# Performance work log

Hardware: AMD Instinct MI355X
Metric: run time of the kernel (lower is better)

## Reference

```python
"""One layer of a bidirectional hybrid encoder trunk (Hymba-style parallel head groups).

Layer (pre-RMSNorm everywhere, shared residual stream):
  x = x + 1/2 * SwiGLU_1(RMSNorm(x))                      # macaron first half-step FFN
  h = RMSNorm(x); P = h @ W_in                            # ONE combined projection
  P -> [A: q,k,v for 8 dilated-attention heads | B: q,k,v for 8 differential heads]
  A: QK-norm + partial rotary, LongNet mixture of dilated sliding windows
     (128,1),(512,4),(2048,16), centred, keys gathered by stride,
     per-pattern outputs combined by their softmax denominators
  B: QK-norm + partial rotary, differential attention softmax(Q1K1) - lam*softmax(Q2K2)
  per-head output RMS norms, concat over head groups, ONE output projection W_out
  x = x + mix
  x = x + 1/2 * SwiGLU_2(RMSNorm(x))                      # macaron second half-step FFN

Input x: (BATCH, SEQ, D_MODEL) float32. Output: (BATCH, SEQ, D_MODEL).
"""
import jax, jax.numpy as jnp
from jax import lax
import numpy as np

D_MODEL = 2048
BATCH = 2
SEQ = 4096
DEPTH = 1

HEAD_DIM = 128
MIX_WIDTH = D_MODEL
A_WIDTH = MIX_WIDTH // 2
B_WIDTH = MIX_WIDTH - A_WIDTH
A_HEADS = A_WIDTH // HEAD_DIM
B_SUB_DIM = HEAD_DIM // 2
B_HEADS = B_WIDTH // (2 * B_SUB_DIM)
B_VDIM = 2 * B_SUB_DIM
IN_WIDTH = 3 * A_WIDTH + 3 * B_WIDTH
D_FF = 5632
ROPE_THETA = 500000.0
ROPE_FRACTION = 4
DILATED_PATTERNS = ((128, 1), (512, 4), (2048, 16))
Q_BLOCK = 128
EPS = 1e-6


def rms_norm(x, g):
    x32 = x.astype(jnp.float32)
    y = x32 * lax.rsqrt(jnp.mean(x32 * x32, axis=-1, keepdims=True) + EPS)
    return (y * g.astype(jnp.float32)).astype(x.dtype)


def swiglu_ffn(x, g, w_in, w_out):
    h = rms_norm(x, g)
    gate, up = jnp.split(h @ w_in, 2, axis=-1)
    return (jax.nn.silu(gate) * up) @ w_out


def partial_rope(x):
    S, hd = x.shape[1], x.shape[-1]
    rd = hd // ROPE_FRACTION
    half = rd // 2
    inv = ROPE_THETA ** (-jnp.arange(0, rd, 2, dtype=jnp.float32) / rd)
    ang = jnp.arange(S, dtype=jnp.float32)[:, None] * inv[None, :]
    bshape = (S,) + (1,) * (x.ndim - 3) + (half,)
    cos = jnp.cos(ang).reshape(bshape).astype(x.dtype)
    sin = jnp.sin(ang).reshape(bshape).astype(x.dtype)
    x1, x2, xp = x[..., :half], x[..., half:rd], x[..., rd:]
    return jnp.concatenate([x1 * cos - x2 * sin, x2 * cos + x1 * sin, xp], axis=-1)


def dilated_offsets():
    offs = []
    for window, dil in DILATED_PATTERNS:
        half = window // (2 * dil)
        offs.append(dil * jnp.arange(-half, half + 1, dtype=jnp.int32))
    return offs


def dilated_mixture_attention(q, k, v):
    B, H, S, hd = q.shape
    scale = hd ** -0.5
    offsets = dilated_offsets()

    def block(i):
        start = i * Q_BLOCK
        qb = lax.dynamic_slice_in_dim(q, start, Q_BLOCK, axis=2)
        pos = start + jnp.arange(Q_BLOCK, dtype=jnp.int32)
        outs, lses = [], []
        for offs in offsets:
            kpos = pos[:, None] + offs[None, :]
            valid = (kpos >= 0) & (kpos < S)
            idx = jnp.clip(kpos, 0, S - 1)
            kg = k[:, :, idx]
            vg = v[:, :, idx]
            s = jnp.einsum('bhqd,bhqkd->bhqk', qb, kg).astype(jnp.float32) * scale
            s = jnp.where(valid[None, None], s, -jnp.inf)
            lse = jax.nn.logsumexp(s, axis=-1)
            p = jnp.exp(s - lse[..., None])
            outs.append(jnp.einsum('bhqk,bhqkd->bhqd', p.astype(v.dtype), vg))
            lses.append(lse)
        o = jnp.stack(outs, axis=3)
        w = jax.nn.softmax(jnp.stack(lses, axis=-1), axis=-1)
        return jnp.einsum('bhqg,bhqgd->bhqd', w.astype(v.dtype), o)

    out = lax.map(block, jnp.arange(S // Q_BLOCK))
    return out.transpose(1, 2, 0, 3, 4).reshape(B, H, S, hd)


def differential_attention(q, k, v, lam):
    B, H, S = q.shape[:3]
    scale = q.shape[-1] ** -0.5

    def block(i):
        qb = lax.dynamic_slice_in_dim(q, i * Q_BLOCK, Q_BLOCK, axis=2)
        s = jnp.einsum('bhqcd,bhkcd->bhcqk', qb, k).astype(jnp.float32) * scale
        p = jax.nn.softmax(s, axis=-1)
        a = p[:, :, 0] - lam * p[:, :, 1]
        return jnp.einsum('bhqk,bhkd->bhqd', a.astype(v.dtype), v)

    out = lax.map(block, jnp.arange(S // Q_BLOCK))
    return out.transpose(1, 2, 0, 3, 4).reshape(B, H, S, v.shape[-1])


def hybrid_layer(x, layer_idx, ffn1_norm, ffn1_w_in, ffn1_w_out, mix_norm, w_in,
                 a_q_norm, a_k_norm, b_q_norm, b_k_norm,
                 lambda_q1, lambda_k1, lambda_q2, lambda_k2,
                 a_out_norm, b_out_norm, w_out, ffn2_norm, ffn2_w_in, ffn2_w_out):
    B, S, _ = x.shape
    x = x + 0.5 * swiglu_ffn(x, ffn1_norm, ffn1_w_in, ffn1_w_out)

    h = rms_norm(x, mix_norm)
    proj = h @ w_in
    a_q, a_k, a_v, b_q, b_k, b_v = jnp.split(
        proj, np.cumsum([A_WIDTH] * 3 + [B_WIDTH] * 2).tolist(), axis=-1)

    a_q = partial_rope(rms_norm(a_q.reshape(B, S, A_HEADS, HEAD_DIM), a_q_norm))
    a_k = partial_rope(rms_norm(a_k.reshape(B, S, A_HEADS, HEAD_DIM), a_k_norm))
    a_v = a_v.reshape(B, S, A_HEADS, HEAD_DIM)
    a_o = dilated_mixture_attention(a_q.transpose(0, 2, 1, 3), a_k.transpose(0, 2, 1, 3),
                                    a_v.transpose(0, 2, 1, 3))
    a_o = rms_norm(a_o, a_out_norm)

    b_q = partial_rope(rms_norm(b_q.reshape(B, S, B_HEADS, 2, B_SUB_DIM), b_q_norm))
    b_k = partial_rope(rms_norm(b_k.reshape(B, S, B_HEADS, 2, B_SUB_DIM), b_k_norm))
    b_v = b_v.reshape(B, S, B_HEADS, B_VDIM)
    lambda_init = 0.8 - 0.6 * float(np.exp(-0.3 * layer_idx))
    lam = (jnp.exp(jnp.sum(lambda_q1.astype(jnp.float32) * lambda_k1.astype(jnp.float32)))
           - jnp.exp(jnp.sum(lambda_q2.astype(jnp.float32) * lambda_k2.astype(jnp.float32)))
           + lambda_init)
    b_o = differential_attention(b_q.transpose(0, 2, 1, 3, 4), b_k.transpose(0, 2, 1, 3, 4),
                                 b_v.transpose(0, 2, 1, 3), lam)
    b_o = rms_norm(b_o, b_out_norm) * (1.0 - lambda_init)

    mixed = jnp.concatenate([a_o.transpose(0, 2, 1, 3).reshape(B, S, A_WIDTH),
                             b_o.transpose(0, 2, 1, 3).reshape(B, S, B_WIDTH)], axis=-1)
    x = x + mixed @ w_out

    x = x + 0.5 * swiglu_ffn(x, ffn2_norm, ffn2_w_in, ffn2_w_out)
    return x


def setup_inputs(seed: int = 0) -> dict:
    key = jax.random.key(seed)
    ks = jax.random.split(key, 20)
    f32 = jnp.float32

    def nrm(k, shape, scale):
        return jax.random.normal(k, shape, f32) * scale

    def gain(k, shape):
        return 1.0 + 0.02 * jax.random.normal(k, shape, f32)

    return {
        "x": jax.random.normal(ks[0], (BATCH, SEQ, D_MODEL), f32),
        "ffn1_norm": gain(ks[1], (DEPTH, D_MODEL)),
        "ffn1_w_in": nrm(ks[2], (DEPTH, D_MODEL, 2 * D_FF), D_MODEL ** -0.5),
        "ffn1_w_out": nrm(ks[3], (DEPTH, D_FF, D_MODEL), D_FF ** -0.5),
        "mix_norm": gain(ks[4], (DEPTH, D_MODEL)),
        "w_in": nrm(ks[5], (DEPTH, D_MODEL, IN_WIDTH), D_MODEL ** -0.5),
        "a_q_norm": gain(ks[6], (DEPTH, HEAD_DIM)),
        "a_k_norm": gain(ks[7], (DEPTH, HEAD_DIM)),
        "b_q_norm": gain(ks[8], (DEPTH, B_SUB_DIM)),
        "b_k_norm": gain(ks[9], (DEPTH, B_SUB_DIM)),
        "lambda_q1": nrm(ks[10], (DEPTH, B_SUB_DIM), 0.1),
        "lambda_k1": nrm(ks[11], (DEPTH, B_SUB_DIM), 0.1),
        "lambda_q2": nrm(ks[12], (DEPTH, B_SUB_DIM), 0.1),
        "lambda_k2": nrm(ks[13], (DEPTH, B_SUB_DIM), 0.1),
        "a_out_norm": gain(ks[14], (DEPTH, HEAD_DIM)),
        "b_out_norm": gain(ks[15], (DEPTH, B_VDIM)),
        "w_out": nrm(ks[16], (DEPTH, MIX_WIDTH, D_MODEL), MIX_WIDTH ** -0.5),
        "ffn2_norm": gain(ks[17], (DEPTH, D_MODEL)),
        "ffn2_w_in": nrm(ks[18], (DEPTH, D_MODEL, 2 * D_FF), D_MODEL ** -0.5),
        "ffn2_w_out": nrm(ks[19], (DEPTH, D_FF, D_MODEL), D_FF ** -0.5),
    }


def reference(x, ffn1_norm, ffn1_w_in, ffn1_w_out, mix_norm, w_in,
              a_q_norm, a_k_norm, b_q_norm, b_k_norm,
              lambda_q1, lambda_k1, lambda_q2, lambda_k2,
              a_out_norm, b_out_norm, w_out, ffn2_norm, ffn2_w_in, ffn2_w_out):
    for l in range(DEPTH):
        x = hybrid_layer(x, l, ffn1_norm[l], ffn1_w_in[l], ffn1_w_out[l], mix_norm[l], w_in[l],
                         a_q_norm[l], a_k_norm[l], b_q_norm[l], b_k_norm[l],
                         lambda_q1[l], lambda_k1[l], lambda_q2[l], lambda_k2[l],
                         a_out_norm[l], b_out_norm[l], w_out[l],
                         ffn2_norm[l], ffn2_w_in[l], ffn2_w_out[l])
    return x
```

## Files before the change

kernel.hip:

```cpp
#include <hip/hip_runtime.h>
#include <hip/hip_cooperative_groups.h>
#include <cstdio>
#include <cstdint>
#include <cmath>
namespace cg = cooperative_groups;
__device__ __forceinline__ int lane_opaque() { unsigned z = 0u; asm volatile("" : "+v"(z)); return (int)__builtin_amdgcn_mbcnt_hi(~0u, __builtin_amdgcn_mbcnt_lo(~0u, z)); }
__device__ __forceinline__ float shflx(float v, int mask, int lane) { return __builtin_bit_cast(float, __builtin_amdgcn_ds_bpermute((lane ^ mask) << 2, __builtin_bit_cast(int, v))); }
namespace pg8 {
#define PG8_LAS __attribute__((address_space(3)))
typedef unsigned short bf16_t;
typedef short bf16x8 __attribute__((ext_vector_type(8)));
typedef float f32x4 __attribute__((ext_vector_type(4)));
typedef unsigned u32x4 __attribute__((ext_vector_type(4)));
constexpr int BM = 256, BK = 64, HALF = 128, HTB = HALF * BK * 2  , STAGE_BYTES = 8 * HTB, NXCD = 8, WGM = 8;

__host__ __device__ __forceinline__ int lds_byte(int r, int c) { const int st = (r >> 4) * 2 + (c >> 5), rr = r & 15, cc = c & 31, ob = rr * 64 + cc * 2; return st * 1024 + (ob ^ (((ob >> 9) & 1) << 5)); }
__host__ __device__ __forceinline__ void stage_rc(int b, int& R, int& C) { const int st = b / 1024, sb = b % 1024, swz = sb ^ (((sb >> 9) & 1) << 5); R = (st >> 1) * 16 + swz / 64; C = (st & 1) * 32 + (swz % 64) / 2; }
__host__ __device__ __forceinline__ int perm32(int rho) { const int n = rho >> 4, i = rho & 15; return 8 * (i >> 2) + 4 * n + (i & 3); }

struct Unit { int pm, pn; };
struct Gemm { const bf16_t* A; const bf16_t* Bt; int M, N, K, ld; };

struct StaticOrder {
    int nM, nN, nwg, G, c;
    __host__ __device__ void init(int M, int N, int G_, int c_) { nM = M / BM; nN = N / BM; nwg = nM * nN; G = G_; c = c_; }
    __host__ __device__ bool next(int i, Unit& u) const {
        const long L = (long)i * G + c; if (L >= nwg) return false;
        int wgid = (int)L; { const int q = nwg / NXCD, r = nwg % NXCD, xcd = wgid % NXCD, off = wgid / NXCD; wgid = (xcd < r ? xcd * (q + 1) : r * (q + 1) + (xcd - r) * q) + off; }
        const int nig = WGM * nN, gid = wgid / nig, fm = gid * WGM, gsz = (nM - fm) < WGM ? (nM - fm) : WGM;
        u.pm = fm + ((wgid % nig) % gsz); u.pn = (wgid % nig) / gsz; return true;
    }
    __device__ __forceinline__ void a_ready(const Unit&) const {}
    __device__ __forceinline__ void done(const Unit&) const {}
};

__device__ __forceinline__ unsigned cvt_pk_bf16(float lo, float hi) { unsigned r; asm volatile("v_cvt_pk_bf16_f32 %0, %1, %2" : "=v"(r) : "v"(lo), "v"(hi)); return r; }
typedef float f32x2 __attribute__((ext_vector_type(2)));

typedef unsigned u32x2 __attribute__((ext_vector_type(2)));
constexpr int LDK = 2176, LDQ = 6272;
__device__ __forceinline__ float fast_silu(float g) { return g * __builtin_amdgcn_rcpf(1.0f + __expf(-g)); }

struct EpiSwiGLU {
    static constexpr bool PERM = true, AFTER_DRAIN = false;
    bf16_t* O; int ldc; const float* rowss;
    __device__ __forceinline__ void operator()(f32x4 (&acc)[2][2][4][2], const Unit& u, int wr, int wc, int fr, int fq) const {
        const int row0 = u.pm * BM + wr * 64 + fr; const int col0 = u.pn * HALF + wc * 32 + 8 * fq;
#pragma unroll
        for (int ai = 0; ai < 2; ++ai)
#pragma unroll
            for (int m = 0; m < 4; ++m) {
                const int row = row0 + ai * HALF + m * 16;
                float rs = 1.0f; if (rowss) rs = __builtin_amdgcn_rsqf(rowss[row] * (1.0f / 2048.0f) + 1e-6f);
                f32x4 g0 = acc[ai][0][m][0] * rs, g1 = acc[ai][0][m][1] * rs, u0 = acc[ai][1][m][0] * rs, u1 = acc[ai][1][m][1] * rs;
                u32x4 w;
                w.x = cvt_pk_bf16(fast_silu(g0[0]) * u0[0], fast_silu(g0[1]) * u0[1]); w.y = cvt_pk_bf16(fast_silu(g0[2]) * u0[2], fast_silu(g0[3]) * u0[3]);
                w.z = cvt_pk_bf16(fast_silu(g1[0]) * u1[0], fast_silu(g1[1]) * u1[1]); w.w = cvt_pk_bf16(fast_silu(g1[2]) * u1[2], fast_silu(g1[3]) * u1[3]);
                *(u32x4*)(O + (size_t)row * ldc + col0) = w;
            }
    }
};

template <bool NORMOUT> struct EpiResid {
    static constexpr bool PERM = false, AFTER_DRAIN = false;
    const float* base; float* out; bf16_t* xn; const float* gain; float* rowss; float alpha;
    __device__ __forceinline__ void operator()(f32x4 (&acc)[2][2][4][2], const Unit& u, int wr, int wc, int fr, int fq) const {
        const int row0 = u.pm * BM + wr * 64 + fr; const int col0 = u.pn * BM + wc * 32 + 4 * fq;
        f32x4 gv[2][2];
        if (NORMOUT) {
#pragma unroll
            for (int bj = 0; bj < 2; ++bj)
#pragma unroll
                for (int n = 0; n < 2; ++n) gv[bj][n] = *(const f32x4*)(gain + col0 + bj * HALF + n * 16);
        }
#pragma unroll
        for (int ai = 0; ai < 2; ++ai) {
            f32x4 bpre[4][2][2];
#pragma unroll
            for (int m = 0; m < 4; ++m) { const size_t off = (size_t)(row0 + ai * HALF + m * 16) * 2048 + col0;
#pragma unroll
                for (int bj = 0; bj < 2; ++bj)
#pragma unroll
                    for (int n = 0; n < 2; ++n) bpre[m][bj][n] = *(const f32x4*)(base + off + bj * HALF + n * 16); }
#pragma unroll
            for (int m = 0; m < 4; ++m) {
                const int row = row0 + ai * HALF + m * 16; const size_t off = (size_t)row * 2048 + col0; float ss = 0.f;
#pragma unroll
                for (int bj = 0; bj < 2; ++bj)
#pragma unroll
                    for (int n = 0; n < 2; ++n) {
                        const f32x4 o = bpre[m][bj][n] + acc[ai][bj][m][n] * alpha;
                        *(f32x4*)(out + off + bj * HALF + n * 16) = o;
                        if (NORMOUT) {
                            ss += (o[0] * o[0] + o[1] * o[1]) + (o[2] * o[2] + o[3] * o[3]);
                            const f32x4 t = o * gv[bj][n]; u32x2 w; w.x = cvt_pk_bf16(t[0], t[1]); w.y = cvt_pk_bf16(t[2], t[3]);
                            *(u32x2*)(xn + (size_t)row * LDK + col0 + bj * HALF + n * 16) = w;
                        }
                    }
                if (NORMOUT) { ss += shflx(ss, 16, fq * 16 + fr); ss += shflx(ss, 32, fq * 16 + fr); if (fq == 0) atomicAdd(rowss + row, ss); }
            }
            asm volatile("" ::: "memory");
        }
    }
};

struct EpiQKV {
    static constexpr bool PERM = false, AFTER_DRAIN = false;
    bf16_t* O; const float* rowss; const float* gtab;
    const float* ropeA; const float* ropeB;
    PG8_LAS float* xch;
    __device__ __forceinline__ void operator()(f32x4 (&acc)[2][2][4][2], const Unit& u, int wr, int wc, int fr, int fq) const {
        asm volatile("" : "+v"(fr), "+v"(fq));
        const int region = u.pn >> 2;
        const int row0 = u.pm * BM + wr * 64 + fr;
#pragma unroll
        for (int ai = 0; ai < 2; ++ai)
#pragma unroll
            for (int m = 0; m < 4; ++m) {
                const float rs = __builtin_amdgcn_rsqf(rowss[row0 + ai * HALF + m * 16] * (1.0f / 2048.0f) + 1e-6f);
#pragma unroll
                for (int bj = 0; bj < 2; ++bj)
#pragma unroll
                    for (int n = 0; n < 2; ++n) acc[ai][bj][m][n] = acc[ai][bj][m][n] * rs;
            }
        const bool isv = (region == 2) || (region == 5);
        if (!isv) {
            const bool isA = region < 2;
#pragma unroll
            for (int ai = 0; ai < 2; ++ai)
#pragma unroll
                for (int m = 0; m < 4; ++m)
#pragma unroll
                    for (int bj = 0; bj < 2; ++bj) {
                        const f32x4 a = acc[ai][bj][m][0], b = acc[ai][bj][m][1];
                        float s = ((a[0] * a[0] + a[1] * a[1]) + (a[2] * a[2] + a[3] * a[3])) + ((b[0] * b[0] + b[1] * b[1]) + (b[2] * b[2] + b[3] * b[3]));
                        s += shflx(s, 16, fq * 16 + fr); s += shflx(s, 32, fq * 16 + fr);
                        if (fq == 0) xch[((ai * HALF + wr * 64 + m * 16 + fr) * 2 + bj) * 4 + wc] = s;
                    }
            asm volatile("s_waitcnt lgkmcnt(0)" ::: "memory"); __builtin_amdgcn_s_barrier(); asm volatile("" ::: "memory");
            const float* gptr = gtab + (region < 2 ? region : region - 1) * 128;
            const int dbase = isA ? wc * 32 : (wc & 1) * 32;
            f32x4 gv[2]; gv[0] = *(const f32x4*)(gptr + dbase + 4 * fq); gv[1] = *(const f32x4*)(gptr + dbase + 16 + 4 * fq);
            const float qs = region == 0 ? (0.08838834764831845f * 1.4426950408889634f) : (region == 3 ? (0.125f * 1.4426950408889634f) : 1.0f);
#pragma unroll
            for (int ai = 0; ai < 2; ++ai)
#pragma unroll
                for (int m = 0; m < 4; ++m) {
                    const int rl = ai * HALF + wr * 64 + m * 16 + fr; const int spos = (u.pm * BM + rl) & 4095;
#pragma unroll
                    for (int bj = 0; bj < 2; ++bj) {
                        const f32x4 p = *(const PG8_LAS f32x4*)(xch + (rl * 2 + bj) * 4);
                        float rn;
                        if (isA) rn = __builtin_amdgcn_rsqf(((p[0] + p[1]) + (p[2] + p[3])) * (1.0f / 128.0f) + 1e-6f);
                        else rn = __builtin_amdgcn_rsqf(((wc < 2) ? (p[0] + p[1]) : (p[2] + p[3])) * (1.0f / 64.0f) + 1e-6f);
                        f32x4 v0 = acc[ai][bj][m][0] * rn * gv[0], v1 = acc[ai][bj][m][1] * rn * gv[1];
                        if (isA) {
                            if (wc == 0) {
                                const f32x4 cs = *(const f32x4*)(ropeA + spos * 16 + 4 * fq), sn = *(const f32x4*)(ropeA + 4096 * 16 + spos * 16 + 4 * fq);
                                const f32x4 x1 = v0, x2 = v1; v0 = x1 * cs - x2 * sn; v1 = x2 * cs + x1 * sn;
                            }
                        } else {
                            if ((wc & 1) == 0) {
                                const f32x4 cs = *(const f32x4*)(ropeB + spos * 8 + 4 * (fq & 1)), sn = *(const f32x4*)(ropeB + 4096 * 8 + spos * 8 + 4 * (fq & 1));
                                f32x4 pt; pt[0] = shflx(v0[0], 32, fq * 16 + fr); pt[1] = shflx(v0[1], 32, fq * 16 + fr); pt[2] = shflx(v0[2], 32, fq * 16 + fr); pt[3] = shflx(v0[3], 32, fq * 16 + fr);
                                v0 = (fq < 2) ? (v0 * cs - pt * sn) : (v0 * cs + pt * sn);
                            }
                        }
                        acc[ai][bj][m][0] = v0 * qs; acc[ai][bj][m][1] = v1 * qs;
                    }
                }
        }
        const int col0 = u.pn * BM + wc * 32 + 4 * fq;
#pragma unroll
        for (int ai = 0; ai < 2; ++ai)
#pragma unroll
            for (int m = 0; m < 4; ++m) { bf16_t* rowp = O + (size_t)(row0 + ai * HALF + m * 16) * LDQ + col0;
#pragma unroll
                for (int bj = 0; bj < 2; ++bj)
#pragma unroll
                    for (int n = 0; n < 2; ++n) { const f32x4 v = acc[ai][bj][m][n]; u32x2 w; w.x = cvt_pk_bf16(v[0], v[1]); w.y = cvt_pk_bf16(v[2], v[3]); *(u32x2*)(rowp + bj * HALF + n * 16) = w; } }
    }
};
// ... 261 lines not shown
    const int tq = r16 + 16 * (32 * ib + r32);
    bf16x8 qf[8];
    { const bf16_t* qp = QKV + (rowbase + tq) * INW + h * 128 + 8 * hh;
#pragma unroll
      for (int ks = 0; ks < 8; ++ks) qf[ks] = *(const bf16x8*)(qp + 16 * ks); }
    f32x16 o[4];
#pragma unroll
    for (int i = 0; i < 4; ++i)
#pragma unroll
        for (int r = 0; r < 16; ++r) o[i][r] = 0.f;
    float lsum = 0.f;
    f32x16 negm;
#pragma unroll
    for (int r = 0; r < 16; ++r) negm[r] = negM;
    const int lrow = lane >> 4, lch = lane & 15;
    const bf16_t* kvg = QKV + rowbase * INW + 1024 + h * 128 + lch * 8;
    LAS char* kst = wl + lrow * KP + lch * 16; LAS char* vst = wl + 32 * KP + lrow * VP + lch * 16;
    const LAS char* kread = wl + r32 * KP + 8 * hh * 2;
    const LAS char* vread = wl + 32 * KP + (4 * hh + q_) * VP + (16 * cb + 4 * p_) * 2;
    int klo0, khi0, klo1, khi1, klo2, khi2;
    { const int bq = 32 * ib;               int lo_i = bq - 64; if (lo_i < 0) lo_i = 0; klo0 = lo_i >> 5; khi0 = (bq + 31 + 64) >> 5;      if (khi0 > 7) khi0 = 7; }
    { const int bq = (r16 >> 2) + 128 * ib; int lo_i = bq - 64; if (lo_i < 0) lo_i = 0; klo1 = lo_i >> 5; khi1 = (bq + 31 * 4 + 64) >> 5;  if (khi1 > 31) khi1 = 31; }
    { const int bq = r16 + 512 * ib;        int lo_i = bq - 64; if (lo_i < 0) lo_i = 0; klo2 = lo_i >> 5; khi2 = (bq + 31 * 16 + 64) >> 5; if (khi2 > 127) khi2 = 127; }
    int pat = 0, kb = klo0;
    u32x4 kr[8], vr[8];
#define DIL_LOAD(PAT, KB) do { const int sh_ = 4 - 2 * (PAT); const int rc_ = r16 & ((1 << sh_) - 1); \
        _Pragma("unroll") for (int i = 0; i < 8; ++i) { const int tok = rc_ + ((32 * (KB) + lrow + 4 * i) << sh_); const bf16_t* gp = kvg + (size_t)tok * INW; kr[i] = *(const u32x4*)gp; vr[i] = *(const u32x4*)(gp + 1024); } } while (0)
    DIL_LOAD(pat, kb);
    for (;;) {
#pragma unroll
        for (int i = 0; i < 8; ++i) { *(LAS u32x4*)(kst + 4 * i * KP) = kr[i]; *(LAS u32x4*)(vst + 4 * i * VP) = vr[i]; }
        __builtin_amdgcn_fence(__ATOMIC_RELEASE, "wavefront"); __builtin_amdgcn_wave_barrier(); __builtin_amdgcn_fence(__ATOMIC_ACQUIRE, "wavefront");
        const int cpat = pat, ckb = kb;
        { const int hi_c = pat == 0 ? khi0 : (pat == 1 ? khi1 : khi2);
          if (kb < hi_c) ++kb; else { ++pat; kb = pat == 1 ? klo1 : klo2; } }
        const bool more = pat < 3;
        if (more) DIL_LOAD(pat, kb);
        const int sh = 4 - 2 * cpat, sq = 16 >> sh;
        const int qi = (r16 >> sh) + sq * 32 * ib + sq * r32;
        f32x16 p = negm;
#pragma unroll
        for (int ks = 0; ks < 8; ++ks) { const bf16x8 kf = *(const LAS bf16x8*)(kread + ks * 32); p = MFMA32(kf, qf[ks], p); }
        float sa = 0.f;
#pragma unroll
        for (int r = 0; r < 16; ++r) { const int dl = 32 * ckb + crow(r, hh) - qi; const float e = __builtin_amdgcn_exp2f(p[r]); const float pv = (dl <= 64 && dl >= -64) ? e : 0.f; p[r] = pv; sa += pv; }
        lsum += sa;
        bf16x8 pf[2]; pf[0] = packp(p, 0); pf[1] = packp(p, 1);
#pragma unroll
        for (int s = 0; s < 2; ++s)
#pragma unroll
            for (int db = 0; db < 4; ++db) {
                const LAS char* a = vread + s * 16 * VP + db * 64;
                const s16x4 lo = vtr(a), hi = vtr(a + 8 * VP);
                const bf16x8 vf = __builtin_shufflevector(lo, hi, 0, 1, 2, 3, 4, 5, 6, 7);
                o[db] = MFMA32(vf, pf[s], o[db]);
            }
        __builtin_amdgcn_fence(__ATOMIC_RELEASE, "wavefront"); __builtin_amdgcn_wave_barrier(); __builtin_amdgcn_fence(__ATOMIC_ACQUIRE, "wavefront");
        if (!more) break;
    }
#undef DIL_LOAD
    lsum += shflx(lsum, 32, lane);
    const float inv = 1.0f / lsum; float ss = 0.f;
#pragma unroll
    for (int db = 0; db < 4; ++db)
#pragma unroll
        for (int r = 0; r < 16; ++r) { const float v = o[db][r] * inv; o[db][r] = v; ss += v * v; }
    ss += shflx(ss, 32, lane);
    const float rn = __builtin_amdgcn_rsqf(ss * (1.0f / 128.0f) + 1e-6f);
    bf16_t* op = MIX + (rowbase + tq) * DMODEL + h * 128;
#pragma unroll
    for (int db = 0; db < 4; ++db)
#pragma unroll
        for (int g4 = 0; g4 < 4; ++g4) { const int d0 = db * 32 + 8 * g4 + 4 * hh; const f32x4 gg = *(const f32x4*)(g_aout + d0);
            u32x2 w; w.x = cvtpk(o[db][4 * g4] * rn * gg[0], o[db][4 * g4 + 1] * rn * gg[1]); w.y = cvtpk(o[db][4 * g4 + 2] * rn * gg[2], o[db][4 * g4 + 3] * rn * gg[3]);
            *(u32x2*)(op + d0) = w; }
}
}

constexpr int NWAVES = 8;
constexpr int DM = 2048, NBATCH = 2, SEQ = 4096, MROWS = NBATCH * SEQ, DFF = 5632, INW = 6144;
constexpr size_t MiB = 1u << 20;
constexpr size_t WS_CTL = 0;
constexpr size_t OFF_GTAB = 1 * MiB - 4096;
constexpr size_t OFF_BAR = 983040, BAR_BYTES = 16384;
constexpr size_t OFF_RS1 = 0, OFF_RS2 = 32768, OFF_ROPEA = 65536, OFF_ROPEB = OFF_ROPEA + 2 * 4096 * 16 * 4;
constexpr int LDK = pg8::LDK, LDQ = pg8::LDQ;
constexpr size_t WS_W1A = 1 * MiB, WS_W1B = WS_W1A + 47 * MiB, WS_WIN = WS_W1B + 22 * MiB, WS_WOUT = WS_WIN + 26 * MiB, WS_W2A = WS_WOUT + 9 * MiB, WS_W2B = WS_W2A + 47 * MiB;
constexpr size_t WS_XN = WS_W2B + 22 * MiB;
constexpr size_t WS_ACT = WS_XN + 34 * MiB;
constexpr size_t WS_MIX = WS_ACT + 98 * MiB;
constexpr size_t WS_END = WS_MIX + 34 * MiB;
constexpr int LDS_BYTES = 155648;
constexpr int XCH_OFF = 131072;
static_assert((size_t)11264 * LDK * 2 <= 47 * MiB && (size_t)6144 * LDK * 2 <= 26 * MiB && (size_t)2048 * LDK * 2 <= 9 * MiB && (size_t)8192 * LDK * 2 <= 34 * MiB && (size_t)8192 * LDQ * 2 <= 98 * MiB && att::INW == LDQ && att::DMODEL == LDK, "ws map");
static_assert(att::DIL_WAVE * 8 <= LDS_BYTES - 64 && 3456 * 4 <= BAR_BYTES && 2 * att::DIFF_TILE <= LDS_BYTES - 64 && XCH_OFF + 8192 <= LDS_BYTES, "LDS map");

#define LAS __attribute__((address_space(3)))
typedef unsigned short bf16;
typedef unsigned v4u __attribute__((ext_vector_type(4)));
typedef unsigned v2u __attribute__((ext_vector_type(2)));
typedef float f32x4 __attribute__((ext_vector_type(4)));
__device__ __forceinline__ unsigned f2bf(float f) { unsigned u = __builtin_bit_cast(unsigned, f); return (u + 0x7fffu + ((u >> 16) & 1u)) >> 16; }
__device__ __forceinline__ unsigned pk2(float lo, float hi) { return f2bf(lo) | (f2bf(hi) << 16); }
__device__ __forceinline__ float wave_sum(float v, int lane) {
#pragma unroll
    for (int o = 1; o < 64; o <<= 1) v += shflx(v, o, lane);
    return v;
}
__device__ __forceinline__ float wave_max(float v, int lane) {
#pragma unroll
    for (int o = 1; o < 64; o <<= 1) v = fmaxf(v, shflx(v, o, lane));
    return v;
}
template <bool GLU> __device__ __forceinline__ void tr_load(const float* W, int N, int item, int lane, f32x4 (&v)[8]) {
    const int nblk = N / 32, kb = item / nblk, nb = item % nblk, k0 = 64 * kb, n0 = 32 * nb;
    const float* src = W + (size_t)(k0 + (lane >> 3)) * N + n0 + 4 * (lane & 7);
#pragma unroll
    for (int i = 0; i < 8; ++i) v[i] = __builtin_nontemporal_load((const f32x4*)(src + (size_t)(8 * i) * N));
}
template <bool GLU> __device__ __forceinline__ void tr_store(int K, int N, bf16* WT, int ldw, LAS float* scr, int item, int lane, const f32x4 (&v)[8]) {
    const int nblk = N / 32, kb = item / nblk, nb = item % nblk, k0 = 64 * kb, n0 = 32 * nb;
    int r0 = n0;
    if (GLU) { const int half = N / 2; r0 = n0 < half ? (n0 >> 7) * 256 + (n0 & 127) : ((n0 - half) >> 7) * 256 + 128 + ((n0 - half) & 127); }
    const int rg = lane >> 3, c4 = lane & 7;
#pragma unroll
    for (int i = 0; i < 8; ++i) { LAS float* d = scr + (8 * i + rg) * 33 + 4 * c4; d[0] = v[i][0]; d[1] = v[i][1]; d[2] = v[i][2]; d[3] = v[i][3]; }
    asm volatile("s_waitcnt lgkmcnt(0)" ::: "memory");
    const int c = lane & 7;
#pragma unroll
    for (int j = 0; j < 4; ++j) { const int n = (lane >> 3) + 8 * j; const LAS float* s = scr + (8 * c) * 33 + n;
        v4u o; o.x = pk2(s[0 * 33], s[1 * 33]); o.y = pk2(s[2 * 33], s[3 * 33]); o.z = pk2(s[4 * 33], s[5 * 33]); o.w = pk2(s[6 * 33], s[7 * 33]);
        *(v4u*)(WT + (size_t)(r0 + n) * ldw + k0 + 8 * c) = o; }
    asm volatile("s_waitcnt lgkmcnt(0)" ::: "memory");
}
template <bool GLU> __device__ __forceinline__ void tr_matrix(const float* W, int K, int N, bf16* WT, int ldw, LAS float* scr, int gw, int NGW, int lane) {
    const int nitems = (K / 64) * (N / 32);
    for (int it = gw; it < nitems; it += 2 * NGW) {
        f32x4 va[8], vb[8]; const int it2 = it + NGW; const bool two = it2 < nitems;
        tr_load<GLU>(W, N, it, lane, va);
        if (two) tr_load<GLU>(W, N, it2, lane, vb);
        tr_store<GLU>(K, N, WT, ldw, scr, it, lane, va);
        if (two) tr_store<GLU>(K, N, WT, ldw, scr, it2, lane, vb);
    }
}

#define XB_TMO      128
#define XB_XCNT(j)  (256  + 64 * (j))
#define XB_XSUB(j)  (1280 + 64 * (j))
#define XB_XGEN(j)  (2304 + 64 * (j))
#define XB_TOP      3328
#define XB_TOPGEN   3392
#define XCD_BAR_WORDS 3456
#define XB_SPIN_CAP (1u << 18)

__device__ __forceinline__ unsigned xb_ld(unsigned* p)              { return __hip_atomic_load(p, __ATOMIC_RELAXED, __HIP_MEMORY_SCOPE_AGENT); }
__device__ __forceinline__ unsigned xb_add(unsigned* p, unsigned v) { return __hip_atomic_fetch_add(p, v, __ATOMIC_RELAXED, __HIP_MEMORY_SCOPE_AGENT); }
__device__ __forceinline__ unsigned xb_xcc_id() { return (unsigned)__builtin_amdgcn_s_getreg((3 << 11) | 20) & 0xFu; }
#define XB_SPIN(cond, bar) do { unsigned _sp = 0; while (cond) { __builtin_amdgcn_s_sleep(1); \
    if ((++_sp & 255u) == 0u) { if (xb_ld(&(bar)[XB_TMO])) break; if (_sp > XB_SPIN_CAP) { atomicAdd(&(bar)[XB_TMO], 1u); break; } } } } while (0)

struct XcdBarrier {
    unsigned* bar; unsigned x; int wid;
    volatile LAS unsigned* st;
};

__device__ __forceinline__ bool xb_lane0() { return lane_opaque() == 0; }
__device__ __forceinline__ XcdBarrier xcd_barrier_post(unsigned* bar, volatile LAS unsigned* st, int wid) {
    XcdBarrier b; b.bar = bar; b.x = xb_xcc_id(); b.st = st; b.wid = wid;
    if (wid == 0 && xb_lane0()) (void)xb_add(&bar[XB_XCNT(b.x)], 1u);
    return b;
}
__device__ __forceinline__ void xcd_barrier_complete(unsigned* bar, unsigned x, unsigned& nloc, unsigned& nx) {
    const unsigned G = gridDim.x * gridDim.y * gridDim.z;
    unsigned sum, cnt, mine, sp = 0u;
    for (;;) {
        sum = 0u; cnt = 0u; mine = 0u;
#pragma unroll
        for (unsigned j = 0; j < 16; ++j) { const unsigned c = xb_ld(&bar[XB_XCNT(j)]); sum += c; cnt += (c > 0u) ? 1u : 0u; mine = (j == x) ? c : mine; }
        if (sum == G) break;
        __builtin_amdgcn_s_sleep(1);
        if ((++sp & 255u) == 0u) { if (xb_ld(&bar[XB_TMO])) break; if (sp > XB_SPIN_CAP) { atomicAdd(&bar[XB_TMO], 1u); break; } }
    }
    nloc = mine > 0u ? mine : 1u; nx = cnt > 0u ? cnt : 1u;
}

__device__ __forceinline__ void xcd_barrier(const XcdBarrier& b) {
    asm volatile("s_waitcnt vmcnt(0)" ::: "memory");
    __syncthreads();
    if (b.wid == 0 && xb_lane0()) {
        unsigned* bar = b.bar;
        __builtin_amdgcn_s_waitcnt(0);
        unsigned nloc = b.st[0], nx = b.st[1];
        if (nloc == 0u) { xcd_barrier_complete(bar, b.x, nloc, nx); b.st[0] = nloc; b.st[1] = nx; }
        const unsigned old = xb_add(&bar[XB_XSUB(b.x)], 1u);
        const unsigned gen = old / nloc;
        if (old + 1u == (gen + 1u) * nloc) {
            __builtin_amdgcn_fence(__ATOMIC_RELEASE, "agent");
            asm volatile("s_waitcnt vmcnt(0)" ::: "memory");
            const unsigned og = xb_add(&bar[XB_TOP], 1u);
            const unsigned tg = og / nx;
            if (og + 1u == (tg + 1u) * nx) xb_add(&bar[XB_TOPGEN], 1u);
            else XB_SPIN(xb_ld(&bar[XB_TOPGEN]) == tg, bar);
            __builtin_amdgcn_fence(__ATOMIC_ACQUIRE, "agent");
            xb_add(&bar[XB_XGEN(b.x)], 1u);
            asm volatile("s_waitcnt vmcnt(0)" ::: "memory");
        } else {
            XB_SPIN(xb_ld(&bar[XB_XGEN(b.x)]) == gen, bar);
            __builtin_amdgcn_fence(__ATOMIC_ACQUIRE, "agent");
            asm volatile("s_waitcnt vmcnt(0)" ::: "memory");
        }
    }
    __syncthreads();
}

struct Args {
    const float* in[20]; float* out; unsigned char* ws;
    float invA[16]; float invB[8];
};

__global__ void __launch_bounds__(NWAVES * 64) hybrid_fwd(Args args) {
    extern __shared__ __attribute__((aligned(16))) unsigned char lds_raw[];
    cg::grid_group grid = cg::this_grid();
    LAS unsigned char* lds = (LAS unsigned char*)lds_raw;
    const int wid = __builtin_amdgcn_readfirstlane((int)threadIdx.x >> 6);
#define fresh_lane() lane_opaque()
    const int lane = fresh_lane(), tid = wid * 64 + lane;
    const int G = gridDim.x, bx = blockIdx.x;
    unsigned char* ws = args.ws;
    volatile LAS unsigned* MISC = (volatile LAS unsigned*)(lds + LDS_BYTES - 64);
    if (tid < 16) MISC[tid] = 0u;
    __syncthreads();
    const XcdBarrier bar = xcd_barrier_post((unsigned*)(ws + OFF_BAR), MISC + 8, wid);
    if (G == 0x7fffffff) grid.sync();
    const float* x = args.in[0];
    float* out = args.out;
    float* rowss1 = (float*)(ws + OFF_RS1); float* rowss2 = (float*)(ws + OFF_RS2);
    float* gtab = (float*)(ws + OFF_GTAB); float* ropeA = (float*)(ws + OFF_ROPEA); float* ropeB = (float*)(ws + OFF_ROPEB);
    bf16* W1A = (bf16*)(ws + WS_W1A); bf16* W1B = (bf16*)(ws + WS_W1B); bf16* WIN = (bf16*)(ws + WS_WIN); bf16* WOUT = (bf16*)(ws + WS_WOUT);
    bf16* W2A = (bf16*)(ws + WS_W2A); bf16* W2B = (bf16*)(ws + WS_W2B);
    bf16* XN = (bf16*)(ws + WS_XN); bf16* ACT = (bf16*)(ws + WS_ACT); bf16* QKV = (bf16*)(ws + WS_ACT); bf16* MIX = (bf16*)(ws + WS_MIX);

#ifndef REP_P0
#define REP_P0 1
#endif
#ifndef REP_DIFF
#define REP_DIFF 1
#endif
#ifndef REP_DIL
#define REP_DIL 1
#endif
#define REP_G1 1
#define REP_SHADOW 1
#define REP_G2 1
#define REP_G3 1
#define REP_G5 1
#define REP_G6 1
#define REP_G7 1
    for (int rep = 0; rep < REP_P0; ++rep) {
        LAS float* scr = (LAS float*)(lds + wid * 16384);
        const int gw = bx * NWAVES + wid, NGW = G * NWAVES;
        constexpr int I_FA = (DM / 64) * (2 * DFF / 32), I_FB = (DFF / 64) * (DM / 32), I_IN = (DM / 64) * (INW / 32), I_OUT = (DM / 64) * (DM / 32);
        tr_matrix<true>(args.in[2], DM, 2 * DFF, W1A, LDK, scr, gw, NGW, lane);
        const float* g1 = args.in[1];
        for (int m = gw; m < MROWS; m += NGW) {
            const f32x4* xr = (const f32x4*)(x + (size_t)m * DM) + lane; f32x4 v[8]; float s = 0.f;
#pragma unroll
            for (int j = 0; j < 8; ++j) { v[j] = xr[64 * j]; s += (v[j][0] * v[j][0] + v[j][1] * v[j][1]) + (v[j][2] * v[j][2] + v[j][3] * v[j][3]); }
            const float rstd = 1.0f / sqrtf(wave_sum(s, lane) * (1.0f / DM) + 1e-6f);
            v2u* o8 = (v2u*)(XN + (size_t)m * LDK) + lane;
#pragma unroll
            for (int j = 0; j < 8; ++j) { const f32x4 g = *((const f32x4*)g1 + lane + 64 * j); v2u w; w.x = pk2(v[j][0] * rstd * g[0], v[j][1] * rstd * g[1]); w.y = pk2(v[j][2] * rstd * g[2], v[j][3] * rstd * g[3]); o8[64 * j] = w; }
        }
        const int gt = bx * (NWAVES * 64) + tid, NGT = G * NWAVES * 64;
        for (int i = gt; i < 2 * MROWS; i += NGT) rowss1[i] = 0.f;
        if (gt < 512) { const int t = gt >> 7, d = gt & 127; gtab[gt] = t == 0 ? args.in[6][d] : (t == 1 ? args.in[7][d] : (t == 2 ? args.in[8][d & 63] : args.in[9][d & 63])); }
        for (int i = gt; i < 4096 * 24; i += NGT) {
            const int s = i / 24, k = i % 24; const float inv = k < 16 ? args.invA[k] : args.invB[k - 16];
            const float ang = (float)s * inv; double rev = (double)ang * 0.15915494309189535; rev -= floor(rev);
            const float cs = __builtin_amdgcn_cosf((float)rev), sn = __builtin_amdgcn_sinf((float)rev);
            if (k < 16) { ropeA[s * 16 + k] = cs; ropeA[4096 * 16 + s * 16 + k] = sn; } else { ropeB[s * 8 + k - 16] = cs; ropeB[4096 * 8 + s * 8 + k - 16] = sn; }
        }
    }
    xcd_barrier(bar);

    { pg8::Gemm g{XN, W1A, MROWS, 2 * DFF, DM, LDK}; pg8::StaticOrder S; S.init(MROWS, 2 * DFF, G, bx);
      pg8::EpiSwiGLU E{ACT, DFF, nullptr};
      for (int rep = 0; rep < REP_G1; ++rep)
      pg8::gemm_phase<pg8::EpiSwiGLU, pg8::StaticOrder, true, true>(lds, g, S, E, wid); }
    {
        constexpr int NU = (MROWS / 256) * (2 * DFF / 256);
        const int rounds = (NU + G - 1) / G; int first_idle = NU - (rounds - 1) * G, nidle = G - first_idle;
        if (nidle <= 0) { first_idle = 0; nidle = G; }
        if (bx >= first_idle) {
            LAS float* scr = (LAS float*)(lds + wid * 16384);
            const int gw = (bx - first_idle) * NWAVES + wid, NGW = nidle * NWAVES;
            for (int rep = 0; rep < REP_SHADOW; ++rep) {
            tr_matrix<false>(args.in[3], DFF, DM, W1B, DFF, scr, gw, NGW, lane);
            tr_matrix<false>(args.in[5], DM, INW, WIN, LDK, scr, gw, NGW, lane);
            tr_matrix<false>(args.in[16], DM, DM, WOUT, LDK, scr, gw, NGW, lane);
            tr_matrix<true>(args.in[18], DM, 2 * DFF, W2A, LDK, scr, gw, NGW, lane);
            }
        }
    }
    xcd_barrier(bar);
    { pg8::Gemm g{ACT, W1B, MROWS, DM, DFF, DFF}; pg8::StaticOrder S; S.init(MROWS, DM, G, bx);
      if (REP_G2 > 1) { pg8::EpiResid<true> E2{x, out, XN, args.in[4], (float*)(ws + 900000), 0.5f}; pg8::gemm_phase<pg8::EpiResid<true>, pg8::StaticOrder, true, true>(lds, g, S, E2, wid); }
      pg8::EpiResid<true> E{x, out, XN, args.in[4], rowss1, 0.5f};
      pg8::gemm_phase<pg8::EpiResid<true>, pg8::StaticOrder, true, true>(lds, g, S, E, wid); }
    xcd_barrier(bar);
    { pg8::Gemm g{XN, WIN, MROWS, INW, DM, LDK}; pg8::StaticOrder S; S.init(MROWS, INW, G, bx);
      pg8::EpiQKV E{QKV, rowss1, gtab, ropeA, ropeB, (LAS float*)(lds + XCH_OFF)};
      for (int rep = 0; rep < REP_G3; ++rep)
      pg8::gemm_phase<pg8::EpiQKV, pg8::StaticOrder, true, true>(lds, g, S, E, wid); }
    xcd_barrier(bar);
    {
        const float L2E = 1.4426950408889634f;
        const int lane_a = fresh_lane();
        const float gq = fmaxf(fabsf(args.in[6][lane_a]), fabsf(args.in[6][lane_a + 64])), gk = fmaxf(fabsf(args.in[7][lane_a]), fabsf(args.in[7][lane_a + 64]));
        const float negMA = __builtin_bit_cast(float, __builtin_amdgcn_readfirstlane(__builtin_bit_cast(int, -1.02f * 11.313708498984761f * wave_max(gq, lane_a) * wave_max(gk, lane_a) * L2E)));
        const float negMB = __builtin_bit_cast(float, __builtin_amdgcn_readfirstlane(__builtin_bit_cast(int, -1.02f * 8.0f * wave_max(fabsf(args.in[8][lane_a]), lane_a) * wave_max(fabsf(args.in[9][lane_a]), lane_a) * L2E)));
        const float lam = __builtin_bit_cast(float, __builtin_amdgcn_readfirstlane(__builtin_bit_cast(int, __expf(wave_sum(args.in[10][lane_a] * args.in[11][lane_a], lane_a)) - __expf(wave_sum(args.in[12][lane_a] * args.in[13][lane_a], lane_a)) + 0.2f)));
        {
            const int tid_a = wid * 64 + fresh_lane();
            for (int rep = 0; rep < REP_DIFF; ++rep)
            for (int u = bx; u < 512; u += G) {
                const int bh = u >> 5, qblk = u & 31;
                att::diff_unit((LAS char*)lds, QKV, MIX, bh >> 3, bh & 7, qblk, lam, negMB, args.in[15], tid_a, wid, tid_a & 63);
            }
        }
        {
            const int lane_d = fresh_lane();
            for (int rep = 0; rep < REP_DIL; ++rep)
            for (int wu = bx * NWAVES + wid; wu < 2048; wu += G * NWAVES) {
                const int ib = wu & 7, r16 = (wu >> 3) & 15, h = (wu >> 7) & 7, b = wu >> 10;
                att::dil_unit((LAS char*)lds + wid * att::DIL_WAVE, QKV, MIX, b, h, r16, ib, negMA, args.in[14], lane_d);
            }
        }
    }
    xcd_barrier(bar);
    { pg8::Gemm g{MIX, WOUT, MROWS, DM, DM, LDK}; pg8::StaticOrder S; S.init(MROWS, DM, G, bx);
      if (REP_G5 > 1) { pg8::EpiResid<true> E2{out, (float*)(ws + WS_W1A), XN, args.in[17], (float*)(ws + 900000), 1.0f}; pg8::gemm_phase<pg8::EpiResid<true>, pg8::StaticOrder, true, true>(lds, g, S, E2, wid); }
      pg8::EpiResid<true> E{out, out, XN, args.in[17], rowss2, 1.0f};
      pg8::gemm_phase<pg8::EpiResid<true>, pg8::StaticOrder, true, true>(lds, g, S, E, wid); }
    xcd_barrier(bar);
    { pg8::Gemm g{XN, W2A, MROWS, 2 * DFF, DM, LDK}; pg8::StaticOrder S; S.init(MROWS, 2 * DFF, G, bx);
      pg8::EpiSwiGLU E{ACT, DFF, rowss2};
      for (int rep = 0; rep < REP_G6; ++rep)
      pg8::gemm_phase<pg8::EpiSwiGLU, pg8::StaticOrder, true, true>(lds, g, S, E, wid); }
    {
        constexpr int NU = (MROWS / 256) * (2 * DFF / 256);
        const int rounds = (NU + G - 1) / G; int first_idle = NU - (rounds - 1) * G, nidle = G - first_idle;
        if (nidle <= 0) { first_idle = 0; nidle = G; }
        if (bx >= first_idle) tr_matrix<false>(args.in[19], DFF, DM, W2B, DFF, (LAS float*)(lds + wid * 16384), (bx - first_idle) * NWAVES + wid, nidle * NWAVES, fresh_lane());
    }
    xcd_barrier(bar);
    { pg8::Gemm g{ACT, W2B, MROWS, DM, DFF, DFF}; pg8::StaticOrder S; S.init(MROWS, DM, G, bx);
      if (REP_G7 > 1) { pg8::EpiResid<false> E2{out, (float*)(ws + WS_W1A), nullptr, nullptr, nullptr, 0.5f}; pg8::gemm_phase<pg8::EpiResid<false>, pg8::StaticOrder, true, true>(lds, g, S, E2, wid); }
      pg8::EpiResid<false> E{out, out, nullptr, nullptr, nullptr, 0.5f};
      pg8::gemm_phase<pg8::EpiResid<false>, pg8::StaticOrder, true, true>(lds, g, S, E, wid); }
}

extern "C" void kernel_launch(void* const* d_in, const int* in_sizes, int n_in, void* d_out, int out_size, void* d_ws, size_t ws_size, hipStream_t stream) {
    static int grid = 0;
    if (grid == 0) {
        if (n_in != 20 || in_sizes[0] != MROWS * DM || out_size != MROWS * DM || ws_size < WS_END) {
            fprintf(stderr, "kernel_launch: unexpected shapes (n_in %d, in0 %d, out %d, ws %zu < %zu)\n", n_in, n_in > 0 ? in_sizes[0] : -1, out_size, ws_size, (size_t)WS_END); grid = -1; return; }
        int dev = 0, cus = 0, per_cu = 0;
        (void)hipGetDevice(&dev); (void)hipDeviceGetAttribute(&cus, hipDeviceAttributeMultiprocessorCount, dev);
        if (hipFuncSetAttribute((const void*)hybrid_fwd, hipFuncAttributeMaxDynamicSharedMemorySize, LDS_BYTES) != hipSuccess) { fprintf(stderr, "kernel_launch: hipFuncSetAttribute failed\n"); grid = -1; return; }
        if (hipOccupancyMaxActiveBlocksPerMultiprocessor(&per_cu, (const void*)hybrid_fwd, NWAVES * 64, LDS_BYTES) != hipSuccess || per_cu < 1) { fprintf(stderr, "kernel_launch: occupancy query says %d\n", per_cu); per_cu = 1; }
        (void)hipGetLastError();
        grid = cus * per_cu;
    }
    if (grid < 0) return;
    Args a{};
    for (int i = 0; i < 20; ++i) a.in[i] = (const float*)d_in[i];
    a.out = (float*)d_out; a.ws = (unsigned char*)d_ws;
    for (int i = 0; i < 16; ++i) a.invA[i] = (float)pow(500000.0, -(double)i / 16.0);
    for (int i = 0; i < 8; ++i) a.invB[i] = (float)pow(500000.0, -(double)i / 8.0);
    if (hipMemsetAsync((char*)d_ws + OFF_BAR, 0, BAR_BYTES, stream) != hipSuccess) { fprintf(stderr, "kernel_launch: memset failed\n"); return; }
    void* kargs[] = {&a};
    hipError_t e = hipLaunchCooperativeKernel((const void*)hybrid_fwd, dim3(grid), dim3(NWAVES * 64), kargs, LDS_BYTES, stream);
    if (e != hipSuccess) fprintf(stderr, "kernel_launch: cooperative launch failed: %s (grid %d)\n", hipGetErrorString(e), grid);
}
```

Before: 1.542 ms.

## Carry residual stream in bf16 XN and fold RMSNorm gains into weights

The RMSNorm gain vectors are multiplied into the weight rows during the bf16 transpose, so the activation epilogues no longer load or apply gains. The first norm's rsqrt moves into the SwiGLU epilogue through a stored per-row sum of squares. The residual epilogues now read and write only the bf16 XN buffer between stages, so the fp32 output array is written once, at the final FFN. This is meant to cut fp32 residual read and write traffic in the middle GEMM epilogues, at the cost of rounding the residual stream to bf16 between sublayers.

```diff
diff --git a/kernel.hip b/kernel.hip
--- a/kernel.hip
+++ b/kernel.hip
@@ -61,43 +61,40 @@
     }
 };
 
-template <bool NORMOUT> struct EpiResid {
+template <bool BASE_F32, bool WRITE_XN, bool WRITE_OUT> struct EpiResid {
     static constexpr bool PERM = false, AFTER_DRAIN = false;
-    const float* base; float* out; bf16_t* xn; const float* gain; float* rowss; float alpha;
+    const float* base; float* out; bf16_t* xn; float* rowss; float alpha;
     __device__ __forceinline__ void operator()(f32x4 (&acc)[2][2][4][2], const Unit& u, int wr, int wc, int fr, int fq) const {
         const int row0 = u.pm * BM + wr * 64 + fr; const int col0 = u.pn * BM + wc * 32 + 4 * fq;
-        f32x4 gv[2][2];
-        if (NORMOUT) {
-#pragma unroll
-            for (int bj = 0; bj < 2; ++bj)
-#pragma unroll
-                for (int n = 0; n < 2; ++n) gv[bj][n] = *(const f32x4*)(gain + col0 + bj * HALF + n * 16);
-        }
 #pragma unroll
         for (int ai = 0; ai < 2; ++ai) {
             f32x4 bpre[4][2][2];
 #pragma unroll
-            for (int m = 0; m < 4; ++m) { const size_t off = (size_t)(row0 + ai * HALF + m * 16) * 2048 + col0;
+            for (int m = 0; m < 4; ++m) { const int row = row0 + ai * HALF + m * 16;
 #pragma unroll
                 for (int bj = 0; bj < 2; ++bj)
 #pragma unroll
-                    for (int n = 0; n < 2; ++n) bpre[m][bj][n] = *(const f32x4*)(base + off + bj * HALF + n * 16); }
+                    for (int n = 0; n < 2; ++n) {
+                        if (BASE_F32) bpre[m][bj][n] = *(const f32x4*)(base + (size_t)row * 2048 + col0 + bj * HALF + n * 16);
+                        else { const u32x2 w = *(const u32x2*)(xn + (size_t)row * LDK + col0 + bj * HALF + n * 16);
+                               bpre[m][bj][n] = (f32x4){__builtin_bit_cast(float, w.x << 16), __builtin_bit_cast(float, w.x & 0xffff0000u), __builtin_bit_cast(float, w.y << 16), __builtin_bit_cast(float, w.y & 0xffff0000u)}; }
+                    } }
 #pragma unroll
             for (int m = 0; m < 4; ++m) {
-                const int row = row0 + ai * HALF + m * 16; const size_t off = (size_t)row * 2048 + col0; float ss = 0.f;
+                const int row = row0 + ai * HALF + m * 16; float ss = 0.f;
 #pragma unroll
                 for (int bj = 0; bj < 2; ++bj)
 #pragma unroll
                     for (int n = 0; n < 2; ++n) {
                         const f32x4 o = bpre[m][bj][n] + acc[ai][bj][m][n] * alpha;
-                        *(f32x4*)(out + off + bj * HALF + n * 16) = o;
-                        if (NORMOUT) {
+                        if (WRITE_OUT) *(f32x4*)(out + (size_t)row * 2048 + col0 + bj * HALF + n * 16) = o;
+                        if (WRITE_XN) {
                             ss += (o[0] * o[0] + o[1] * o[1]) + (o[2] * o[2] + o[3] * o[3]);
-                            const f32x4 t = o * gv[bj][n]; u32x2 w; w.x = cvt_pk_bf16(t[0], t[1]); w.y = cvt_pk_bf16(t[2], t[3]);
+                            u32x2 w; w.x = cvt_pk_bf16(o[0], o[1]); w.y = cvt_pk_bf16(o[2], o[3]);
                             *(u32x2*)(xn + (size_t)row * LDK + col0 + bj * HALF + n * 16) = w;
                         }
                     }
-                if (NORMOUT) { ss += shflx(ss, 16, fq * 16 + fr); ss += shflx(ss, 32, fq * 16 + fr); if (fq == 0) atomicAdd(rowss + row, ss); }
+                if (WRITE_XN) { ss += shflx(ss, 16, fq * 16 + fr); ss += shflx(ss, 32, fq * 16 + fr); if (fq == 0) atomicAdd(rowss + row, ss); }
             }
             asm volatile("" ::: "memory");
         }
@@ -525,6 +522,7 @@
 constexpr size_t MiB = 1u << 20;
 constexpr size_t WS_CTL = 0;
 constexpr size_t OFF_GTAB = 1 * MiB - 4096;
+constexpr size_t OFF_RS0 = 917504;
 constexpr size_t OFF_BAR = 983040, BAR_BYTES = 16384;
 constexpr size_t OFF_RS1 = 0, OFF_RS2 = 32768, OFF_ROPEA = 65536, OFF_ROPEB = OFF_ROPEA + 2 * 4096 * 16 * 4;
 constexpr int LDK = pg8::LDK, LDQ = pg8::LDQ;
@@ -555,11 +553,14 @@
     for (int o = 1; o < 64; o <<= 1) v = fmaxf(v, shflx(v, o, lane));
     return v;
 }
-template <bool GLU> __device__ __forceinline__ void tr_load(const float* W, int N, int item, int lane, f32x4 (&v)[8]) {
+template <bool GLU> __device__ __forceinline__ void tr_load(const float* W, int N, int item, int lane, f32x4 (&v)[8], const float* gk) {
     const int nblk = N / 32, kb = item / nblk, nb = item % nblk, k0 = 64 * kb, n0 = 32 * nb;
     const float* src = W + (size_t)(k0 + (lane >> 3)) * N + n0 + 4 * (lane & 7);
 #pragma unroll
     for (int i = 0; i < 8; ++i) v[i] = __builtin_nontemporal_load((const f32x4*)(src + (size_t)(8 * i) * N));
+    if (gk) {
+#pragma unroll
+        for (int i = 0; i < 8; ++i) v[i] = v[i] * gk[k0 + (lane >> 3) + 8 * i]; }
 }
 template <bool GLU> __device__ __forceinline__ void tr_store(int K, int N, bf16* WT, int ldw, LAS float* scr, int item, int lane, const f32x4 (&v)[8]) {
     const int nblk = N / 32, kb = item / nblk, nb = item % nblk, k0 = 64 * kb, n0 = 32 * nb;
@@ -576,14 +577,14 @@
         *(v4u*)(WT + (size_t)(r0 + n) * ldw + k0 + 8 * c) = o; }
     asm volatile("s_waitcnt lgkmcnt(0)" ::: "memory");
 }
-template <bool GLU> __device__ __forceinline__ void tr_matrix(const float* W, int K, int N, bf16* WT, int ldw, LAS float* scr, int gw, int NGW, int lane) {
+template <bool GLU, int NIF> __device__ __forceinline__ void tr_matrix(const float* W, int K, int N, bf16* WT, int ldw, LAS float* scr, int gw, int NGW, int lane, const float* gk) {
     const int nitems = (K / 64) * (N / 32);
-    for (int it = gw; it < nitems; it += 2 * NGW) {
-        f32x4 va[8], vb[8]; const int it2 = it + NGW; const bool two = it2 < nitems;
-        tr_load<GLU>(W, N, it, lane, va);
-        if (two) tr_load<GLU>(W, N, it2, lane, vb);
-        tr_store<GLU>(K, N, WT, ldw, scr, it, lane, va);
-        if (two) tr_store<GLU>(K, N, WT, ldw, scr, it2, lane, vb);
+    for (int it = gw; it < nitems; it += NIF * NGW) {
+        f32x4 v[NIF][8];
+#pragma unroll
+        for (int j = 0; j < NIF; ++j) if (it + j * NGW < nitems) tr_load<GLU>(W, N, it + j * NGW, lane, v[j], gk);
+#pragma unroll
+        for (int j = 0; j < NIF; ++j) if (it + j * NGW < nitems) tr_store<GLU>(K, N, WT, ldw, scr, it + j * NGW, lane, v[j]);
     }
 }
 
@@ -703,16 +704,16 @@
         LAS float* scr = (LAS float*)(lds + wid * 16384);
         const int gw = bx * NWAVES + wid, NGW = G * NWAVES;
         constexpr int I_FA = (DM / 64) * (2 * DFF / 32), I_FB = (DFF / 64) * (DM / 32), I_IN = (DM / 64) * (INW / 32), I_OUT = (DM / 64) * (DM / 32);
-        tr_matrix<true>(args.in[2], DM, 2 * DFF, W1A, LDK, scr, gw, NGW, lane);
-        const float* g1 = args.in[1];
+        tr_matrix<true, 2>(args.in[2], DM, 2 * DFF, W1A, LDK, scr, gw, NGW, lane, args.in[1]);
+        float* rowss0 = (float*)(ws + OFF_RS0);
         for (int m = gw; m < MROWS; m += NGW) {
             const f32x4* xr = (const f32x4*)(x + (size_t)m * DM) + lane; f32x4 v[8]; float s = 0.f;
 #pragma unroll
             for (int j = 0; j < 8; ++j) { v[j] = xr[64 * j]; s += (v[j][0] * v[j][0] + v[j][1] * v[j][1]) + (v[j][2] * v[j][2] + v[j][3] * v[j][3]); }
-            const float rstd = 1.0f / sqrtf(wave_sum(s, lane) * (1.0f / DM) + 1e-6f);
+            s = wave_sum(s, lane); if (lane == 0) rowss0[m] = s;
             v2u* o8 = (v2u*)(XN + (size_t)m * LDK) + lane;
 #pragma unroll
-            for (int j = 0; j < 8; ++j) { const f32x4 g = *((const f32x4*)g1 + lane + 64 * j); v2u w; w.x = pk2(v[j][0] * rstd * g[0], v[j][1] * rstd * g[1]); w.y = pk2(v[j][2] * rstd * g[2], v[j][3] * rstd * g[3]); o8[64 * j] = w; }
+            for (int j = 0; j < 8; ++j) { v2u w; w.x = pk2(v[j][0], v[j][1]); w.y = pk2(v[j][2], v[j][3]); o8[64 * j] = w; }
         }
         const int gt = bx * (NWAVES * 64) + tid, NGT = G * NWAVES * 64;
         for (int i = gt; i < 2 * MROWS; i += NGT) rowss1[i] = 0.f;
@@ -727,29 +728,27 @@
     xcd_barrier(bar);
 
     { pg8::Gemm g{XN, W1A, MROWS, 2 * DFF, DM, LDK}; pg8::StaticOrder S; S.init(MROWS, 2 * DFF, G, bx);
-      pg8::EpiSwiGLU E{ACT, DFF, nullptr};
-      for (int rep = 0; rep < REP_G1; ++rep)
+      pg8::EpiSwiGLU E{ACT, DFF, (const float*)(ws + OFF_RS0)};
       pg8::gemm_phase<pg8::EpiSwiGLU, pg8::StaticOrder, true, true>(lds, g, S, E, wid); }
     {
         constexpr int NU = (MROWS / 256) * (2 * DFF / 256);
         const int rounds = (NU + G - 1) / G; int first_idle = NU - (rounds - 1) * G, nidle = G - first_idle;
         if (nidle <= 0) { first_idle = 0; nidle = G; }
         if (bx >= first_idle) {
-            LAS float* scr = (LAS float*)(lds + wid * 16384);
+            LAS float* scr = (LAS float*)(lds + wid * 16384); const int lane_c = fresh_lane();
             const int gw = (bx - first_idle) * NWAVES + wid, NGW = nidle * NWAVES;
             for (int rep = 0; rep < REP_SHADOW; ++rep) {
-            tr_matrix<false>(args.in[3], DFF, DM, W1B, DFF, scr, gw, NGW, lane);
-            tr_matrix<false>(args.in[5], DM, INW, WIN, LDK, scr, gw, NGW, lane);
-            tr_matrix<false>(args.in[16], DM, DM, WOUT, LDK, scr, gw, NGW, lane);
-            tr_matrix<true>(args.in[18], DM, 2 * DFF, W2A, LDK, scr, gw, NGW, lane);
+            tr_matrix<false, 2>(args.in[3], DFF, DM, W1B, DFF, scr, gw, NGW, lane_c, nullptr);
+            tr_matrix<false, 2>(args.in[5], DM, INW, WIN, LDK, scr, gw, NGW, lane_c, args.in[4]);
+            tr_matrix<false, 2>(args.in[16], DM, DM, WOUT, LDK, scr, gw, NGW, lane_c, nullptr);
+            tr_matrix<true, 2>(args.in[18], DM, 2 * DFF, W2A, LDK, scr, gw, NGW, lane_c, args.in[17]);
             }
         }
     }
     xcd_barrier(bar);
     { pg8::Gemm g{ACT, W1B, MROWS, DM, DFF, DFF}; pg8::StaticOrder S; S.init(MROWS, DM, G, bx);
-      if (REP_G2 > 1) { pg8::EpiResid<true> E2{x, out, XN, args.in[4], (float*)(ws + 900000), 0.5f}; pg8::gemm_phase<pg8::EpiResid<true>, pg8::StaticOrder, true, true>(lds, g, S, E2, wid); }
-      pg8::EpiResid<true> E{x, out, XN, args.in[4], rowss1, 0.5f};
-      pg8::gemm_phase<pg8::EpiResid<true>, pg8::StaticOrder, true, true>(lds, g, S, E, wid); }
+      pg8::EpiResid<true, true, false> E{x, nullptr, XN, rowss1, 0.5f};
+      pg8::gemm_phase<pg8::EpiResid<true, true, false>, pg8::StaticOrder, true, true>(lds, g, S, E, wid); }
     xcd_barrier(bar);
     { pg8::Gemm g{XN, WIN, MROWS, INW, DM, LDK}; pg8::StaticOrder S; S.init(MROWS, INW, G, bx);
       pg8::EpiQKV E{QKV, rowss1, gtab, ropeA, ropeB, (LAS float*)(lds + XCH_OFF)};
@@ -782,9 +781,8 @@
     }
     xcd_barrier(bar);
     { pg8::Gemm g{MIX, WOUT, MROWS, DM, DM, LDK}; pg8::StaticOrder S; S.init(MROWS, DM, G, bx);
-      if (REP_G5 > 1) { pg8::EpiResid<true> E2{out, (float*)(ws + WS_W1A), XN, args.in[17], (float*)(ws + 900000), 1.0f}; pg8::gemm_phase<pg8::EpiResid<true>, pg8::StaticOrder, true, true>(lds, g, S, E2, wid); }
-      pg8::EpiResid<true> E{out, out, XN, args.in[17], rowss2, 1.0f};
-      pg8::gemm_phase<pg8::EpiResid<true>, pg8::StaticOrder, true, true>(lds, g, S, E, wid); }
+      pg8::EpiResid<false, true, false> E{nullptr, nullptr, XN, rowss2, 1.0f};
+      pg8::gemm_phase<pg8::EpiResid<false, true, false>, pg8::StaticOrder, true, true>(lds, g, S, E, wid); }
     xcd_barrier(bar);
     { pg8::Gemm g{XN, W2A, MROWS, 2 * DFF, DM, LDK}; pg8::StaticOrder S; S.init(MROWS, 2 * DFF, G, bx);
       pg8::EpiSwiGLU E{ACT, DFF, rowss2};
@@ -794,13 +792,12 @@
         constexpr int NU = (MROWS / 256) * (2 * DFF / 256);
         const int rounds = (NU + G - 1) / G; int first_idle = NU - (rounds - 1) * G, nidle = G - first_idle;
         if (nidle <= 0) { first_idle = 0; nidle = G; }
-        if (bx >= first_idle) tr_matrix<false>(args.in[19], DFF, DM, W2B, DFF, (LAS float*)(lds + wid * 16384), (bx - first_idle) * NWAVES + wid, nidle * NWAVES, fresh_lane());
+        if (bx >= first_idle) tr_matrix<false, 2>(args.in[19], DFF, DM, W2B, DFF, (LAS float*)(lds + wid * 16384), (bx - first_idle) * NWAVES + wid, nidle * NWAVES, fresh_lane(), nullptr);
     }
     xcd_barrier(bar);
     { pg8::Gemm g{ACT, W2B, MROWS, DM, DFF, DFF}; pg8::StaticOrder S; S.init(MROWS, DM, G, bx);
-      if (REP_G7 > 1) { pg8::EpiResid<false> E2{out, (float*)(ws + WS_W1A), nullptr, nullptr, nullptr, 0.5f}; pg8::gemm_phase<pg8::EpiResid<false>, pg8::StaticOrder, true, true>(lds, g, S, E2, wid); }
-      pg8::EpiResid<false> E{out, out, nullptr, nullptr, nullptr, 0.5f};
-      pg8::gemm_phase<pg8::EpiResid<false>, pg8::StaticOrder, true, true>(lds, g, S, E, wid); }
+      pg8::EpiResid<false, false, true> E{nullptr, out, XN, nullptr, 0.5f};
+      pg8::gemm_phase<pg8::EpiResid<false, false, true>, pg8::StaticOrder, true, true>(lds, g, S, E, wid); }
 }
 
 extern "C" void kernel_launch(void* const* d_in, const int* in_sizes, int n_in, void* d_out, int out_size, void* d_ws, size_t ws_size, hipStream_t stream) {
```

Measured after the change: 1.518 ms. Within noise of the previous version (-1.6%).
